# Kernel optimization log

Measured on AMD Instinct MI355X. Metric: run time of the kernel, lower is better.

## Reference

```python
import math
import jax
import jax.numpy as jnp
from jax import lax
import numpy as np

D_MODEL = 1024
BATCH = 16
SEQ = 2048
DEPTH = 2

CTX_LEN = 256
GRID_W = 64
N_BRANCHES = 4
BRANCH_WIDTH = 512
POOL_WIDTH = 512
POOL_GROUP = 128
POOL_WINDOWS = (2, 4, 8, 16)
SSD_HEADS = 8
SSD_HEADDIM = 64
SSD_INNER = SSD_HEADS * SSD_HEADDIM
SSD_GROUPS = 2
SSD_STATE = 64
SSD_XBC = SSD_INNER + 2 * SSD_GROUPS * SSD_STATE
SSD_CONV = 5
SSD_CHUNK = 128
DIFF_HEADS = 4
DIFF_DK = 64
DIFF_DV = 2 * DIFF_DK
DIFF_QK_WIDTH = DIFF_HEADS * 2 * DIFF_DK
DIFF_V_WIDTH = DIFF_HEADS * DIFF_DV
ATTN_BLOCK = 128
ROPE_BASE = 10000.0
SGU_WIDTH = 512
SGU_GROUPS = 4
SGU_GROUP_W = SGU_WIDTH // SGU_GROUPS
SGU_CHUNK = 128
N_EXPERTS = 16
EXPERT_FF = 512
EC_CAPACITY_FACTOR = 2
LN_EPS = 1e-5
ALPHA = (2 * DEPTH) ** 0.25
BETA = (8 * DEPTH) ** -0.25
PROJ_WIDTHS = (POOL_WIDTH, SSD_INNER, SSD_XBC, 2 * SSD_HEADS, DIFF_QK_WIDTH, DIFF_QK_WIDTH, DIFF_V_WIDTH, 2 * SGU_WIDTH)
IN_COLS = sum(PROJ_WIDTHS)


def layer_norm(x, g, b):
    xf = x.astype(jnp.float32)
    mu = jnp.mean(xf, axis=-1, keepdims=True)
    var = jnp.mean(jnp.square(xf - mu), axis=-1, keepdims=True)
    return ((xf - mu) * lax.rsqrt(var + LN_EPS) * g + b).astype(x.dtype)


def rms_norm(xf, g):
    return xf * lax.rsqrt(jnp.mean(jnp.square(xf), axis=-1, keepdims=True) + LN_EPS) * g


def modulate(x, shift, scale):
    return x * (1 + scale) + shift


def flip(t):
    return jnp.flip(t, axis=1)


def pool_mix(xp, pool_w, pool_scale):
    bsz, n, _ = xp.shape
    xf = xp.astype(jnp.float32)
    cs = jnp.concatenate([jnp.zeros((bsz, 1, POOL_WIDTH), jnp.float32), jnp.cumsum(xf, axis=1)], axis=1)
    t = jnp.arange(n)
    outs = []
    for g, w in enumerate(POOL_WINDOWS):
        lo = jnp.clip(t - w // 2, 0, n)
        hi = jnp.clip(t + w // 2, 0, n)
        csg = cs[:, :, g * POOL_GROUP:(g + 1) * POOL_GROUP]
        mean = (csg[:, hi] - csg[:, lo]) / (hi - lo).astype(jnp.float32)[None, :, None]
        outs.append(mean - xf[:, :, g * POOL_GROUP:(g + 1) * POOL_GROUP])
    pooled = jnp.stack(outs, axis=2).astype(xp.dtype)
    mixed = jnp.einsum('bngc,gcd->bngd', pooled, pool_w).reshape(bsz, n, POOL_WIDTH)
    return mixed * pool_scale


def depthwise_conv(x, w, b):
    ch = x.shape[-1]
    y = lax.conv_general_dilated(x, w[:, None, :].astype(x.dtype), window_strides=(1,),
                                 padding=[(SSD_CONV // 2, SSD_CONV // 2)],
                                 dimension_numbers=('NWC', 'WIO', 'NWC'), feature_group_count=ch)
    return y + b


def ssd_prep(xbc, dt_raw, conv_w, conv_b, dt_bias):
    bsz, n, _ = xbc.shape
    xbc = jax.nn.silu(depthwise_conv(xbc, conv_w, conv_b))
    xs, bm, cm = jnp.split(xbc, [SSD_INNER, SSD_INNER + SSD_GROUPS * SSD_STATE], axis=-1)
    dt = jax.nn.softplus(dt_raw.astype(jnp.float32).reshape(bsz, n, 2, SSD_HEADS) + dt_bias.astype(jnp.float32))
    return (xs.reshape(bsz, n, SSD_HEADS, SSD_HEADDIM),
            bm.reshape(bsz, n, SSD_GROUPS, SSD_STATE),
            cm.reshape(bsz, n, SSD_GROUPS, SSD_STATE),
            dt[:, :, 0], dt[:, :, 1])


def ssd_chunked(x, dt, a_neg, bmat, cmat, init_state, with_output):
    f32 = jnp.float32
    bsz, n, nh, hp = x.shape
    nc = n // SSD_CHUNK
    rep = nh // SSD_GROUPS
    xdt = (x.astype(f32) * dt[..., None]).reshape(bsz, nc, SSD_CHUNK, nh, hp)
    a_cs = jnp.cumsum((dt * a_neg).reshape(bsz, nc, SSD_CHUNK, nh).transpose(0, 3, 1, 2), axis=-1)
    bh = jnp.repeat(bmat.astype(f32), rep, axis=2).reshape(bsz, nc, SSD_CHUNK, nh, SSD_STATE)
    ch = jnp.repeat(cmat.astype(f32), rep, axis=2).reshape(bsz, nc, SSD_CHUNK, nh, SSD_STATE)
    decay_to_end = jnp.exp(a_cs[..., -1:] - a_cs)
    chunk_states = jnp.einsum('bclhn,bhcl,bclhp->bchpn', bh, decay_to_end, xdt)
    chunk_decay = jnp.exp(a_cs[..., -1])

    def carry_step(state, inp):
        s_k, d_k = inp
        return state * d_k[:, :, None, None] + s_k, state

    final, entering = lax.scan(carry_step, init_state,
                               (jnp.moveaxis(chunk_states, 1, 0), jnp.moveaxis(chunk_decay, 2, 0)))
    if not with_output:
        return None, final
    entering = jnp.moveaxis(entering, 0, 1)
    seg = a_cs[..., :, None] - a_cs[..., None, :]
    lower = jnp.tril(jnp.ones((SSD_CHUNK, SSD_CHUNK), dtype=bool))
    lmat = jnp.exp(jnp.where(lower, seg, -jnp.inf))
    scores = jnp.einsum('bclhn,bcshn->bhcls', ch, bh) * lmat
    y = (jnp.einsum('bhcls,bcshp->bclhp', scores, xdt)
         + jnp.einsum('bclhn,bchpn,bhcl->bclhp', ch, entering, jnp.exp(a_cs)))
    return y.reshape(bsz, n, nh, hp), final


def ssd_finish(y_f, y_b, xs, z, d_skip, g):
    bsz, n = z.shape[:2]
    y = y_f + y_b + d_skip.astype(jnp.float32)[:, None] * xs.astype(jnp.float32)
    y = y.reshape(bsz, n, SSD_INNER) * jax.nn.silu(z.astype(jnp.float32))
    return rms_norm(y, g.astype(jnp.float32)).astype(z.dtype)


def rotate(x, pos):
    half = x.shape[-1] // 2
    inv = ROPE_BASE ** (-jnp.arange(half, dtype=jnp.float32) / half)
    ang = pos.astype(jnp.float32)[:, None] * inv
    cos = jnp.cos(ang)[None, :, None, :]
    sin = jnp.sin(ang)[None, :, None, :]
    xf = x.astype(jnp.float32)
    x1, x2 = xf[..., :half], xf[..., half:]
    return jnp.concatenate([x1 * cos - x2 * sin, x1 * sin + x2 * cos], axis=-1).astype(x.dtype)


def axial_rope(x, rows, cols):
    half = x.shape[-1] // 2
    return jnp.concatenate([rotate(x[..., :half], rows), rotate(x[..., half:], cols)], axis=-1)


def diff_heads(q, rows, cols, use_rope):
    bsz, n, _ = q.shape
    q = q.reshape(bsz, n, DIFF_HEADS * 2, DIFF_DK)
    if use_rope:
        q = axial_rope(q, rows, cols)
    q = q.reshape(bsz, n, DIFF_HEADS, 2, DIFF_DK).transpose(0, 2, 3, 1, 4)
    return q[:, :, 0], q[:, :, 1]


def value_heads(v):
    bsz, n, _ = v.shape
    return v.reshape(bsz, n, DIFF_HEADS, DIFF_DV).transpose(0, 2, 1, 3)


def diff_attend(q1, q2, k1, k2, v, lam):
    scale = DIFF_DK ** -0.5
    s1 = jnp.einsum('bhqd,bhkd->bhqk', q1, k1).astype(jnp.float32) * scale
    s2 = jnp.einsum('bhqd,bhkd->bhqk', q2, k2).astype(jnp.float32) * scale
    a = jax.nn.softmax(s1, axis=-1) - lam * jax.nn.softmax(s2, axis=-1)
    return jnp.einsum('bhqk,bhkd->bhqd', a.astype(v.dtype), v)


def blocked_diff_attention(q1, q2, k1, k2, v, lam):
    bsz, nh, n, dk = q1.shape
    nb = n // ATTN_BLOCK

    def blocks(q):
        return q.reshape(bsz, nh, nb, ATTN_BLOCK, dk).transpose(2, 0, 1, 3, 4)

    out = lax.map(lambda qq: diff_attend(qq[0], qq[1], k1, k2, v, lam), (blocks(q1), blocks(q2)))
    return out.transpose(1, 2, 0, 3, 4).reshape(bsz, nh, n, DIFF_DV)


def diff_head_norm(o, g, lam_init):
    bsz, nh, n, dv = o.shape
    of = rms_norm(o.astype(jnp.float32), g.astype(jnp.float32)) * (1.0 - lam_init)
    return of.transpose(0, 2, 1, 3).reshape(bsz, n, nh * dv).astype(o.dtype)


def spatial_gating(uv, ln_g, ln_b, w_s, b_s):
    bsz, n, _ = uv.shape
    u, v = jnp.split(jax.nn.gelu(uv), 2, axis=-1)
    v = layer_norm(v, ln_g, ln_b)
    vg = v.reshape(bsz, n // SGU_CHUNK, SGU_CHUNK, SGU_GROUPS, SGU_GROUP_W)
    vm = jnp.einsum('gpq,bcqgd->bcpgd', w_s, vg) + b_s.T[None, None, :, :, None]
    return u * vm.reshape(bsz, n, SGU_WIDTH)


def merge_branches(h, branches, w_gate, w_branch, w_out):
    acc = jax.nn.sigmoid(h @ w_gate[0]) * (branches[0] @ w_branch[0])
    for k in range(1, N_BRANCHES):
        acc = acc + jax.nn.sigmoid(h @ w_gate[k]) * (branches[k] @ w_branch[k])
    return acc @ w_out


def token_mixer(h_lat, h_ctx, rows, cols, layer_idx, need_ctx, w_in, conv_w, conv_b, a_log, dt_bias,
                ssd_d, ssd_norm_g, diff_lambda, diff_norm_g, pool_w, pool_scale, sgu_ln_g, sgu_ln_b,
                sgu_w, sgu_b, w_gate, w_branch, w_out):
    offsets = np.cumsum(PROJ_WIDTHS)[:-1].tolist()
    pool_l, z_l, xbc_l, dt_l, q_l, k_l, v_l, uv_l = jnp.split(h_lat @ w_in, offsets, axis=-1)
    pool_c, z_c, xbc_c, dt_c, q_c, k_c, v_c, uv_c = jnp.split(h_ctx @ w_in, offsets, axis=-1)

    y_pool_l = pool_mix(pool_l, pool_w, pool_scale)

    a_neg = -jnp.exp(a_log.astype(jnp.float32))
    xs_c, bm_c, cm_c, dtf_c, dtb_c = ssd_prep(xbc_c, dt_c, conv_w, conv_b, dt_bias)
    zero = jnp.zeros((h_ctx.shape[0], SSD_HEADS, SSD_HEADDIM, SSD_STATE), jnp.float32)
    yf_c, sf_c = ssd_chunked(xs_c, dtf_c, a_neg[0], bm_c, cm_c, zero, need_ctx)
    yb_c, sb_c = ssd_chunked(flip(xs_c), flip(dtb_c), a_neg[1], flip(bm_c), flip(cm_c), zero, need_ctx)
    xs_l, bm_l, cm_l, dtf_l, dtb_l = ssd_prep(xbc_l, dt_l, conv_w, conv_b, dt_bias)
    yf_l, _ = ssd_chunked(xs_l, dtf_l, a_neg[0], bm_l, cm_l, sf_c, True)
    yb_l, _ = ssd_chunked(flip(xs_l), flip(dtb_l), a_neg[1], flip(bm_l), flip(cm_l), sb_c, True)
    y_ssd_l = ssd_finish(yf_l, flip(yb_l), xs_l, z_l, ssd_d, ssd_norm_g)

    lam_init = 0.8 - 0.6 * math.exp(-0.3 * layer_idx)
    dl = diff_lambda.astype(jnp.float32)
    lam = jnp.exp(jnp.sum(dl[0] * dl[1])) - jnp.exp(jnp.sum(dl[2] * dl[3])) + lam_init
    q1_l, q2_l = diff_heads(q_l, rows, cols, True)
    k1_l, k2_l = diff_heads(k_l, rows, cols, True)
    k1_c, k2_c = diff_heads(k_c, rows, cols, False)
    vh_l, vh_c = value_heads(v_l), value_heads(v_c)
    k1_all = jnp.concatenate([k1_l, k1_c], axis=2)
    k2_all = jnp.concatenate([k2_l, k2_c], axis=2)
    v_all = jnp.concatenate([vh_l, vh_c], axis=2)
    y_diff_l = diff_head_norm(blocked_diff_attention(q1_l, q2_l, k1_all, k2_all, v_all, lam), diff_norm_g, lam_init)

    y_sgu_l = spatial_gating(uv_l, sgu_ln_g, sgu_ln_b, sgu_w, sgu_b)

    y_lat = merge_branches(h_lat, (y_pool_l, y_ssd_l, y_diff_l, y_sgu_l), w_gate, w_branch, w_out)
# ... rest of the reference not shown
```

## Files before the change

kernel.hip:

```cpp
#include <hip/hip_runtime.h>
#include <hip/hip_cooperative_groups.h>
#include <cstdio>
#include <cstdint>
namespace cg = cooperative_groups;

typedef unsigned short u16;
using bf16x8 = __attribute__((ext_vector_type(8))) short;
using bf16x4 = __attribute__((ext_vector_type(4))) short;
using f32x4 = __attribute__((ext_vector_type(4))) float;
using u32x4 = __attribute__((ext_vector_type(4))) unsigned;

#define DI __device__ __forceinline__
#define MFMA16(a, b, c) __builtin_amdgcn_mfma_f32_16x16x32_bf16((a), (b), (c), 0, 0, 0)

constexpr int NB = 16, SEQ = 2048, CTXL = 256, SP = 2304, NTOK = NB * SP, DM = 1024;
constexpr int HROWS = 8 * SP;
constexpr int INC = 4368, INP = 4480;
constexpr int NFFN_LAT = 65536, NFFN_ALL = 73728;
constexpr float LN_EPS = 1e-5f;
constexpr float ALPHA = 1.41421356237309515f;
constexpr int SMEM_BYTES = 81920;
constexpr int NPHASE = 2 + 2 * (2 * 4 + 7);


constexpr size_t al256(size_t x) { return (x + 255) & ~(size_t)255; }
constexpr size_t U_ = (size_t)NTOK * 512 * 2;
constexpr size_t OFF_WinT = 0;
constexpr size_t OFF_WgT = OFF_WinT + al256((size_t)2 * INP * 1024 * 2);
constexpr size_t OFF_WbT = OFF_WgT + al256((size_t)2 * 4 * 1024 * 1024 * 2);
constexpr size_t OFF_WoT = OFF_WbT + al256((size_t)2 * 4 * 1024 * 512 * 2);
constexpr size_t OFF_poolT = OFF_WoT + al256((size_t)2 * 1024 * 1024 * 2);
constexpr size_t OFF_sguW = OFF_poolT + al256((size_t)2 * 4 * 128 * 128 * 2);
constexpr size_t OFF_mod = OFF_sguW + al256((size_t)2 * 4 * 128 * 128 * 2);
constexpr size_t OFF_rope = OFF_mod + al256((size_t)2 * 17 * 6144 * 4);
constexpr size_t OFF_lamv = OFF_rope + al256(64 * 16 * 2 * 4);
constexpr size_t OFF_bar = OFF_lamv + 256;
constexpr size_t OFF_aff = OFF_bar + 32768;
constexpr size_t OFF_rank = OFF_aff + al256((size_t)NTOK * 16 * 4);
constexpr size_t OFF_ssq = OFF_rank + al256((size_t)NTOK * 16 * 4);
constexpr size_t OFF_tokidx = OFF_ssq + al256((size_t)NTOK * 8 * 4);
constexpr size_t OFF_gatev = OFF_tokidx + al256((size_t)NFFN_ALL * 4);
constexpr size_t OFF_dtbuf = OFF_gatev + al256((size_t)NFFN_ALL * 4);
constexpr size_t OFF_decay = OFF_dtbuf + al256((size_t)HROWS * 16 * 4);
constexpr size_t OFF_H = OFF_decay + al256((size_t)8 * 2 * 8 * 18 * 4);
constexpr size_t OFF_Y = OFF_H + 2 * U_;
constexpr size_t OFF_o1 = OFF_Y;
constexpr size_t OFF_cstate = OFF_Y + U_ / 2;
constexpr size_t OFF_enter = OFF_Y + U_ / 2 + U_;
constexpr size_t OFF_RM = OFF_Y + 2 * U_;
constexpr size_t OFF_xp = OFF_RM;
constexpr size_t OFF_z = OFF_xp + U_ / 2;
constexpr size_t OFF_xbc = OFF_z + U_ / 2;
constexpr size_t OFF_q = OFF_xbc + (U_ / 4) * 3;
constexpr size_t OFF_k = OFF_q + U_ / 2;
constexpr size_t OFF_vT = OFF_k + U_ / 2;
constexpr size_t OFF_gvT = OFF_vT + U_ / 2;
constexpr size_t OFF_br0 = OFF_gvT + U_ / 2;
constexpr size_t OFF_br1 = OFF_br0 + U_;
constexpr size_t OFF_br2 = OFF_br1 + U_;
constexpr size_t OFF_br3 = OFF_br2 + U_;
constexpr size_t OFF_acc = OFF_RM;
constexpr size_t OFF_W13T = OFF_RM;
constexpr size_t OFF_W2T = OFF_W13T + (size_t)16 * 1024 * 1024 * 2;
constexpr size_t OFF_hid = OFF_W2T + (size_t)16 * 1024 * 512 * 2;
constexpr size_t OFF_ye = OFF_hid + (size_t)NFFN_ALL * 512 * 2;
constexpr size_t WS_MIX_END = OFF_br3 + U_;
constexpr size_t WS_FFN_END = OFF_ye + (size_t)NFFN_ALL * 1024 * 2;
constexpr size_t WS_NEED = WS_MIX_END > WS_FFN_END ? WS_MIX_END : WS_FFN_END;

struct Params {
  const float *x, *c, *ctx, *c_ctx, *w_mod, *b_mod, *w_in, *conv_w, *conv_b, *a_log, *dt_bias, *ssd_d, *ssd_norm_g,
      *diff_lambda, *diff_norm_g, *pool_w, *pool_scale, *sgu_ln_g, *sgu_ln_b, *sgu_w, *sgu_b, *w_gate, *w_branch, *w_out,
      *ln1_g, *ln1_b, *w_router, *w1, *w3, *w2, *ln2_g, *ln2_b;
  float* out;
  char* ws;
};

DI int TID() { int t = (int)__builtin_amdgcn_workitem_id_x(); asm volatile("" : "+v"(t)); return t; }
typedef __bf16 bf2_t __attribute__((ext_vector_type(2)));
typedef float f2_t __attribute__((ext_vector_type(2)));
typedef unsigned u32x2 __attribute__((ext_vector_type(2)));
DI unsigned pack2(float a, float b) { f2_t v = {a, b}; return __builtin_bit_cast(unsigned, __builtin_convertvector(v, bf2_t)); }
DI u16 f2bf(float x) { return (u16)(pack2(x, 0.f) & 0xffffu); }
DI float bf2f(u16 v) { return __uint_as_float(((unsigned)v) << 16); }
DI float sigmoidf_(float x) { return __builtin_amdgcn_rcpf(1.f + __expf(-x)); }
DI float siluf_(float x) { return x * __builtin_amdgcn_rcpf(1.f + __expf(-x)); }
DI float geluf_(float x) { float y = 0.7978845608028654f * (x + 0.044715f * x * x * x); float t = 1.f - 2.f * __builtin_amdgcn_rcpf(__expf(2.f * y) + 1.f); return 0.5f * x * (1.f + t); }
DI float softplusf_(float x) { return x > 20.f ? x : log1pf(__expf(x)); }
DI bf16x4 pack4(float a, float b, float c, float d) { u32x2 r = {pack2(a, b), pack2(c, d)}; return __builtin_bit_cast(bf16x4, r); }
DI bf16x4 pack4v(f32x4 v) { return pack4(v[0], v[1], v[2], v[3]); }
DI float wave_sum(float v) { for (int o = 32; o > 0; o >>= 1) v += __shfl_xor(v, o); return v; }

template <int MI, int NI, bool SWAP, bool LOWREG = false>
DI void mma_lds(const u16* As, int lda, const u16* Bs, int ldb, int ksteps, f32x4 (&acc)[MI][NI], int fr, int fq) {
  for (int ks = 0; ks < ksteps; ++ks) {
    if (LOWREG) __builtin_amdgcn_sched_barrier(0);
    bf16x8 a[MI], b[NI];
#pragma unroll
    for (int m = 0; m < MI; ++m) a[m] = *(const bf16x8*)(As + (m * 16 + fr) * lda + ks * 32 + fq * 8);
#pragma unroll
    for (int n = 0; n < NI; ++n) b[n] = *(const bf16x8*)(Bs + (n * 16 + fr) * ldb + ks * 32 + fq * 8);
#pragma unroll
    for (int m = 0; m < MI; ++m)
#pragma unroll
      for (int n = 0; n < NI; ++n) acc[m][n] = SWAP ? MFMA16(b[n], a[m], acc[m][n]) : MFMA16(a[m], b[n], acc[m][n]);
  }
}

constexpr int LDT = 72;
template <int NI, bool SWAP, bool GATHER, bool PF2 = true>
DI void gemm_main(const u16* __restrict__ A, int lda, const int* __restrict__ aidx, int arow0, const u16* __restrict__ Bt, int ldb, int brow0,
                  int K, f32x4 (&acc)[4][NI], u16* smem) {
  constexpr int BN = NI * 32;
  constexpr int NBL = BN / 32;
  const int tid = TID(), wave = tid >> 6, lane = tid & 63, fr = lane & 15, fq = lane >> 4;
  const int wr = wave >> 1, wc = wave & 1;
  u16* As = smem;
// ... 275 lines not shown
    const float* md = ((float*)(P.ws + OFF_mod)) + ((size_t)l * 17 + (lat ? s : 16)) * 6144;
    float m3[16], m4[16];
    load_row_f32(md + 3 * 1024, lane, m3); load_row_f32(md + 4 * 1024, lane, m4);
#pragma unroll
    for (int i = 0; i < 16; ++i) v[i] = v[i] * (1.f + m4[i]) + m3[i];
    store_row_bf16(((u16*)(P.ws + OFF_H)) + (size_t)row * DM, lane, v);
    float lg[16];
#pragma unroll
    for (int e = 0; e < 16; ++e) {
      float a = 0.f;
#pragma unroll
      for (int k = 0; k < 4; ++k) {
        float4 w = *(const float4*)(wT + e * 1024 + lane * 4 + 256 * k);
        a += v[4 * k] * w.x + v[4 * k + 1] * w.y + v[4 * k + 2] * w.z + v[4 * k + 3] * w.w;
      }
      lg[e] = a;
    }
#pragma unroll
    for (int e = 0; e < 16; ++e) lg[e] = wave_sum(lg[e]);
    float mx = lg[0];
#pragma unroll
    for (int e = 1; e < 16; ++e) mx = fmaxf(mx, lg[e]);
    float sum = 0.f;
#pragma unroll
    for (int e = 0; e < 16; ++e) { lg[e] = expf(lg[e] - mx); sum += lg[e]; }
    float inv = 1.f / sum;
    if (lane < 16) {
      float mine = 0.f;
#pragma unroll
      for (int e = 0; e < 16; ++e) if (lane == e) mine = lg[e];
      ((float*)(P.ws + OFF_aff))[(size_t)row * 16 + lane] = mine * inv;
    }
  }
  for (int it = blockIdx.x; it < 16 * 384; it += gridDim.x) ffn_cvt_item(P, l, it, smem);
}

DI int block_excl_scan(int v, int* red, int tid, int& total) {
  const int lane = tid & 63, wave = tid >> 6;
  int inc = v;
#pragma unroll
  for (int o = 1; o < 64; o <<= 1) { int t = __shfl_up(inc, o); if (lane >= o) inc += t; }
  __syncthreads();
  if (lane == 63) red[wave] = inc;
  __syncthreads();
  int base = 0;
#pragma unroll
  for (int w = 0; w < 4; ++w) { int t = red[w]; if (w < wave) base += t; }
  total = red[0] + red[1] + red[2] + red[3];
  return base + inc - v;
}

DI void phase_topk(const Params& P, int l, char* smem) {
  const bool last = (l == 1);
  const int tid = TID();
  unsigned* keys = (unsigned*)smem;
  int* red = (int*)(smem + 8192);
  const int nitems = last ? 256 : 512;
  for (int it = blockIdx.x; it < nitems; it += gridDim.x) {
    const bool isctx = it >= 256;
    const int se = it & 255, s = se >> 4, e = se & 15;
    const int n = isctx ? CTXL : SEQ, cap = isctx ? 32 : 256;
    const int row0 = s * SP + (isctx ? SEQ : 0);
    const int per = n >> 8;
    __syncthreads();
    for (int i = tid; i < n; i += 256) keys[i] = __float_as_uint(((float*)(P.ws + OFF_aff))[(size_t)(row0 + i) * 16 + e]);
    __syncthreads();
    unsigned kv[8];
#pragma unroll
    for (int j = 0; j < 8; ++j) kv[j] = (j < per) ? keys[tid * per + j] : 0u;
    unsigned prefix = 0u;
    int krem = cap;
    for (int bit = 31; bit >= 0; --bit) {
      const unsigned himask = (bit == 31) ? 0u : (0xFFFFFFFFu << (bit + 1));
      const unsigned want = prefix | (1u << bit);
      int c = 0;
#pragma unroll
      for (int j = 0; j < 8; ++j) c += (j < per && ((kv[j] & (himask | (1u << bit))) == want)) ? 1 : 0;
      c = (int)wave_sum((float)c);
      __syncthreads();
      if ((tid & 63) == 0) red[tid >> 6] = c;
      __syncthreads();
      const int cnt = red[0] + red[1] + red[2] + red[3];
      if (cnt >= krem) prefix = want; else krem -= cnt;
    }
    const unsigned T = prefix;
    int cgt = 0, ceq = 0;
#pragma unroll
    for (int j = 0; j < 8; ++j) if (j < per) { cgt += kv[j] > T ? 1 : 0; ceq += kv[j] == T ? 1 : 0; }
    int tot_gt, tot_eq, tot_sel;
    (void)block_excl_scan(cgt, red, tid, tot_gt);
// ... 337 lines not shown
      *(u32x4*)(vp) = rv[0]; *(u32x4*)(vp + 8) = rv[1]; *(u32x4*)(vp + 16) = rv[2]; *(u32x4*)(vp + 24) = rv[3];
    };
    gloadK(0); gloadV(0);
    __syncthreads();
    sstore(0);
    __syncthreads();
    for (int t = 0; t < nkt; ++t) {
      const int cur = t & 1;
      if (t + 1 < nkt) gloadK(t + 1);
      const u16* Kc = Ks + cur * KT;
      const u16* Vc = Vs + cur * VT;
      f32x4 st[4][2];
#pragma unroll
      for (int k4 = 0; k4 < 4; ++k4) { st[k4][0] = f32x4{0.f, 0.f, 0.f, 0.f}; st[k4][1] = f32x4{0.f, 0.f, 0.f, 0.f}; }
#pragma unroll
      for (int k4 = 0; k4 < 4; ++k4)
#pragma unroll
        for (int ks = 0; ks < 2; ++ks) {
          bf16x8 a = *(const bf16x8*)(Kc + (k4 * 16 + fr) * LDT + ks * 32 + fq * 8);
          st[k4][0] = MFMA16(a, qf[0][ks], st[k4][0]);
          st[k4][1] = MFMA16(a, qf[1][ks], st[k4][1]);
          if (ks == 1 && (k4 & 1)) __builtin_amdgcn_sched_barrier(0);
        }
      __builtin_amdgcn_sched_barrier(0);
#pragma unroll
      for (int qb = 0; qb < 2; ++qb) {
        float mx = -INFINITY;
#pragma unroll
        for (int k4 = 0; k4 < 4; ++k4)
#pragma unroll
          for (int j = 0; j < 4; ++j) mx = fmaxf(mx, st[k4][qb][j]);
        mx = fmaxf(mx, __shfl_xor(mx, 16));
        mx = fmaxf(mx, __shfl_xor(mx, 32));
        float mnew = fmaxf(mrow[qb], mx);
        float alpha = __builtin_amdgcn_exp2f((mrow[qb] - mnew) * LOG2E);
        mrow[qb] = mnew;
        float moff = mnew * LOG2E;
        float ps = 0.f;
#pragma unroll
        for (int k4 = 0; k4 < 4; ++k4)
#pragma unroll
          for (int j = 0; j < 4; ++j) { float pv = __builtin_amdgcn_exp2f(st[k4][qb][j] * LOG2E - moff); st[k4][qb][j] = pv; ps += pv; }
        lrow[qb] = lrow[qb] * alpha + ps;
#pragma unroll
        for (int d = 0; d < 8; ++d) { ot[d][qb][0] *= alpha; ot[d][qb][1] *= alpha; ot[d][qb][2] *= alpha; ot[d][qb][3] *= alpha; }
      }
      __builtin_amdgcn_sched_barrier(0);
      if (t + 1 < nkt) gloadV(t + 1);
#pragma unroll
      for (int ks2 = 0; ks2 < 2; ++ks2) {
        bf16x8 pf[2];
#pragma unroll
        for (int qb = 0; qb < 2; ++qb) {
          bf16x4 lo = pack4v(st[2 * ks2][qb]), hi = pack4v(st[2 * ks2 + 1][qb]);
          pf[qb] = __builtin_shufflevector(lo, hi, 0, 1, 2, 3, 4, 5, 6, 7);
        }
#pragma unroll
        for (int d = 0; d < 8; ++d) {
          const u16* vp = Vc + (d * 16 + fr) * LDT + ks2 * 32 + fq * 4;
          bf16x4 lo = *(const bf16x4*)vp, hi = *(const bf16x4*)(vp + 16);
          bf16x8 a = __builtin_shufflevector(lo, hi, 0, 1, 2, 3, 4, 5, 6, 7);
          ot[d][0] = MFMA16(a, pf[0], ot[d][0]);
          ot[d][1] = MFMA16(a, pf[1], ot[d][1]);
          if ((d & 3) == 3) __builtin_amdgcn_sched_barrier(0);
        }
      }
      if (t + 1 < nkt) sstore(cur ^ 1);
      __syncthreads();
    }
#pragma unroll
    for (int qb = 0; qb < 2; ++qb) {
      float lt = lrow[qb];
      lt += __shfl_xor(lt, 16);
      lt += __shfl_xor(lt, 32);
      float inv = 1.f / lt;
      size_t hrow = (size_t)(hrow_q0 + qb * 16 + fr);
      if (sub == 0) {
#pragma unroll
// ... 47 lines not shown
      v = v * __builtin_amdgcn_rcpf(1.f + __expf(-v));
      const int tok = tok0 + ii;
      if (scale) v *= scale[tok];
      if (TRANS) dst[cl * ld + tok] = f2bf(v); else dst[tok * ld + cl] = f2bf(v);
    }
  }
}

DI void ssd_scalars(const Params& P, int l, int hrow0, int h, int dir, float* dts, float* S, float* tmp) {
  const int tid = TID();
  const float aneg = -expf(P.a_log[l * 16 + dir * 8 + h]);
  float a = 0.f, inc = 0.f;
  if (tid < 128) {
    float raw = ((float*)(P.ws + OFF_dtbuf))[(size_t)(hrow0 + tid) * 16 + dir * 8 + h] + P.dt_bias[l * 16 + dir * 8 + h];
    float dt = softplusf_(raw);
    dts[tid] = dt;
    a = dt * aneg;
    inc = a;
    const int lane = tid & 63;
#pragma unroll
    for (int o = 1; o < 64; o <<= 1) { float t = __shfl_up(inc, o); if (lane >= o) inc += t; }
    if (lane == 63) tmp[tid >> 6] = inc;
  }
  __syncthreads();
  if (tid < 128) {
    const float t0 = tmp[0], t1 = tmp[1];
    const float pre = inc + (tid >= 64 ? t0 : 0.f);
    S[tid] = (dir == 0) ? pre : (t0 + t1) - pre + a;
  }
  __syncthreads();
}

constexpr int SSD_STATE_STRIDE = 18 * 4096;
DI void ssd_state_item(const Params& P, int l, int hb, int item, char* smem) {
  const int tid = TID(), wave = tid >> 6, lane = tid & 63, fr = lane & 15, fq = lane >> 4;
  const int dir = item & 1, h = (item >> 1) & 7, jp = (item >> 4) % 18, bl = (item >> 4) / 18;
  const bool lat = jp < 16;
  const int n = lat ? SEQ : CTXL;
  const int p0 = lat ? jp * 128 : (jp - 16) * 128;
  const int seqbase = bl * SP + (lat ? 0 : SEQ);
  const int hrow0 = bl * SP + jp * 128;
  u16* At = (u16*)smem;
  u16* Bt = At + 64 * LDK;
  float* dts = (float*)(Bt + 64 * LDK);
  float* S = dts + 128;
  float* wgt = S + 128;
  __syncthreads();
  ssd_scalars(P, l, hrow0, h, dir, dts, S, wgt);
  const float total = (dir == 0) ? S[127] : S[0];
  __syncthreads();
  if (tid < 128) wgt[tid] = dts[tid] * __expf(total - S[tid]);
  __syncthreads();
  const u16* xb = ((u16*)(P.ws + OFF_xbc)) + (size_t)seqbase * 768;
  conv_stage<true>(P, l, xb, h * 64, n, p0, At, LDK, wgt);
  conv_stage<true>(P, l, xb, 512 + (h >> 2) * 64, n, p0, Bt, LDK, nullptr);
  __syncthreads();
  const int wr = wave >> 1, wc = wave & 1;
  f32x4 acc[2][2];
#pragma unroll
  for (int m = 0; m < 2; ++m) { acc[m][0] = f32x4{0.f, 0.f, 0.f, 0.f}; acc[m][1] = f32x4{0.f, 0.f, 0.f, 0.f}; }
  mma_lds<2, 2, false>(At + wr * 32 * LDK, LDK, Bt + wc * 32 * LDK, LDK, 4, acc, fr, fq);
  float* cs = ((float*)(P.ws + OFF_cstate)) + (((size_t)(bl * 2 + dir) * 8 + h) * 18 + jp) * 4096;
#pragma unroll
  for (int m = 0; m < 2; ++m)
#pragma unroll
    for (int nn = 0; nn < 2; ++nn)
#pragma unroll
      for (int j = 0; j < 4; ++j) cs[(wr * 32 + m * 16 + fq * 4 + j) * 64 + wc * 32 + nn * 16 + fr] = acc[m][nn][j];
  if (tid == 0) ((float*)(P.ws + OFF_decay))[((bl * 2 + dir) * 8 + h) * 18 + jp] = __expf(total);
}

DI void phase_carry(const Params& P) {
  const int total = 8 * 2 * 8 * 4096;
  for (int idx = blockIdx.x * 256 + TID(); idx < total; idx += gridDim.x * 256) {
    int pn = idx & 4095, bdh = idx >> 12;
    int dir = (bdh >> 3) & 1;
    const float* __restrict__ cs = ((const float*)(P.ws + OFF_cstate)) + (size_t)bdh * SSD_STATE_STRIDE + pn;
    u16* __restrict__ en = ((u16*)(P.ws + OFF_enter)) + (size_t)bdh * SSD_STATE_STRIDE + pn;
    const float* __restrict__ dc = ((const float*)(P.ws + OFF_decay)) + bdh * 18;
    float cv[18], dv[18];
#pragma unroll
    for (int jp = 0; jp < 18; ++jp) { cv[jp] = cs[(size_t)jp * 4096]; dv[jp] = dc[jp]; }
    float state = 0.f;
    if (dir == 0) {
#pragma unroll
      for (int st = 0; st < 18; ++st) {
        const int jp = st < 2 ? 16 + st : st - 2;
        en[(size_t)jp * 4096] = f2bf(state);
        state = state * dv[jp] + cv[jp];
      }
    } else {
#pragma unroll
      for (int st = 0; st < 18; ++st) {
        const int jp = 17 - st;
        en[(size_t)jp * 4096] = f2bf(state);
        state = state * dv[jp] + cv[jp];
      }
    }
  }
}

DI void ssd_out_item(const Params& P, int l, int hb, int item, char* smem) {
  const int tid = TID(), wave = tid >> 6, lane = tid & 63, fr = lane & 15, fq = lane >> 4;
  const int h = item & 7, jp = (item >> 3) % 18, bl = (item >> 3) / 18;
  const bool lat = jp < 16;
  const int n = lat ? SEQ : CTXL;
  const int p0 = lat ? jp * 128 : (jp - 16) * 128;
  const int seqbase = bl * SP + (lat ? 0 : SEQ);
  const int hrow0 = bl * SP + jp * 128;
  u16* Cs = (u16*)smem;
  u16* xT = Cs + 128 * LDT;
  u16* Et = xT + 64 * LDK;
  u16* Un = Et + 64 * LDT;
  float* fs = (float*)(Un + 128 * LDK);
  float* dts = fs;
  float* S = fs + 128;
  float* tmp = fs + 256;
  const int grp = h >> 2;
  __syncthreads();
  const u16* xb = ((u16*)(P.ws + OFF_xbc)) + (size_t)seqbase * 768;
  conv_stage<false>(P, l, xb, 640 + grp * 64, n, p0, Cs, LDT, nullptr);
  conv_stage<false>(P, l, xb, 512 + grp * 64, n, p0, Un, LDT, nullptr);
  conv_stage<true>(P, l, xb, h * 64, n, p0, xT, LDK, nullptr);
  __syncthreads();
  f32x4 cb[2][8];
#pragma unroll
  for (int m = 0; m < 2; ++m)
#pragma unroll
    for (int nn = 0; nn < 8; ++nn) cb[m][nn] = f32x4{0.f, 0.f, 0.f, 0.f};
  mma_lds<2, 8, false>(Cs + wave * 32 * LDT, LDT, Un, LDT, 2, cb, fr, fq);
  f32x4 yacc[2][4];
#pragma unroll
  for (int m = 0; m < 2; ++m)
#pragma unroll
    for (int nn = 0; nn < 4; ++nn) yacc[m][nn] = f32x4{0.f, 0.f, 0.f, 0.f};
#pragma unroll 1
  for (int dir = 0; dir < 2; ++dir) {
    __syncthreads();
    ssd_scalars(P, l, hrow0, h, dir, dts, S, tmp);
#pragma unroll
    for (int m = 0; m < 2; ++m)
#pragma unroll
      for (int j = 0; j < 4; ++j) {
        int lrow = wave * 32 + m * 16 + fq * 4 + j;
        float Sl = S[lrow];
#pragma unroll
        for (int nn = 0; nn < 8; ++nn) {
          int s = nn * 16 + fr;
          bool ok = dir == 0 ? (s <= lrow) : (s >= lrow);
          float coef = ok ? __expf(Sl - S[s]) * dts[s] : 0.f;
          Un[lrow * LDK + s] = f2bf(cb[m][nn][j] * coef);
        }
      }
    {
      const u16* en = ((u16*)(P.ws + OFF_enter)) + (((size_t)(bl * 2 + dir) * 8 + h) * 18 + jp) * 4096;
      for (int cid = tid; cid < 512; cid += 256) {
// ... 16 lines not shown
      for (int nn = 0; nn < 4; ++nn)
#pragma unroll
        for (int j = 0; j < 4; ++j) yacc[m][nn][j] += e * yi[m][nn][j];
    }
  }
  const float dsk = P.ssd_d[l * 8 + h];
  const float* gn = P.ssd_norm_g + l * 512 + h * 64;
#pragma unroll
  for (int m = 0; m < 2; ++m) {
    int lrow = wave * 32 + m * 16 + fr;
    float ss = 0.f;
#pragma unroll
    for (int nn = 0; nn < 4; ++nn) {
      int pc = nn * 16 + fq * 4;
      bf16x4 zz = *(const bf16x4*)(((u16*)(P.ws + OFF_z)) + (size_t)(hrow0 + lrow) * 512 + h * 64 + pc);
      float4 g4 = *(const float4*)(gn + pc);
      float gg[4] = {g4.x, g4.y, g4.z, g4.w};
      float o[4];
#pragma unroll
      for (int j = 0; j < 4; ++j) {
        float y = yacc[m][nn][j] + dsk * bf2f(xT[(pc + j) * LDK + lrow]);
        y *= siluf_(bf2f((u16)zz[j]));
        ss += y * y;
        o[j] = y * gg[j];
      }
      *(bf16x4*)(((u16*)(P.ws + OFF_br1)) + ((size_t)hb * HROWS + hrow0 + lrow) * 512 + h * 64 + pc) = pack4(o[0], o[1], o[2], o[3]);
    }
    ss += __shfl_xor(ss, 16);
    ss += __shfl_xor(ss, 32);
    if (fq == 0) ((float*)(P.ws + OFF_ssq))[((size_t)hb * HROWS + hrow0 + lrow) * 8 + h] = ss;
  }
}

DI float bflo(unsigned p) { return __uint_as_float(p << 16); }
DI float bfhi(unsigned p) { return __uint_as_float(p & 0xffff0000u); }

DI void merge_tile(const Params& P, int l, int mt, int nt, char* smem) {
  const int row0 = mt * 128;
#pragma unroll 1
  for (int kq = 0; kq < 4; ++kq) {
    unsigned gp[4][4][2];
    {
      f32x4 g[4][4];
      zero_acc<4>(g);
      gemm_main<4, true, false, true>(((u16*)(P.ws + OFF_H)), DM, nullptr, row0, ((u16*)(P.ws + OFF_WgT)) + ((size_t)l * 4 + kq) * 1024 * 1024, 1024, nt * 128, 1024, g, (u16*)smem);
#pragma unroll
      for (int m = 0; m < 4; ++m)
#pragma unroll
        for (int n = 0; n < 4; ++n) {
          gp[m][n][0] = pack2(sigmoidf_(g[m][n][0]), sigmoidf_(g[m][n][1]));
          gp[m][n][1] = pack2(sigmoidf_(g[m][n][2]), sigmoidf_(g[m][n][3]));
        }
    }
    f32x4 bb[4][4];
    zero_acc<4>(bb);
    const u16* br = ((u16*)(P.ws + OFF_br0)) + (size_t)kq * (U_ / 2);
    gemm_main<4, true, false, false>(br, 512, nullptr, row0, ((u16*)(P.ws + OFF_WbT)) + ((size_t)l * 4 + kq) * 1024 * 512, 512, nt * 128, 512, bb, (u16*)smem);
    const int tid = TID(), wave = tid >> 6, lane = tid & 63, fr = lane & 15, fq = lane >> 4;
    const int wr = wave >> 1, wc = wave & 1;
#pragma unroll
    for (int m = 0; m < 4; ++m) {
      const int r = row0 + wr * 64 + m * 16 + fr;
      float rs = 1.f;
      if (kq == 1) {
        const float* sq = ((float*)(P.ws + OFF_ssq)) + (size_t)r * 8;
        float4 a = *(const float4*)sq, b = *(const float4*)(sq + 4);
        rs = rsqrtf((a.x + a.y + a.z + a.w + b.x + b.y + b.z + b.w) * (1.f / 512.f) + LN_EPS);
      }
// ... 71 lines not shown
  }
}

DI void phase_ffn2(const Params& P, int l, char* smem, int ph) {
  const bool last = (l == 1);
  const int tid = TID(), wave = tid >> 6, lane = tid & 63, fr = lane & 15, fq = lane >> 4;
  const int wr = wave >> 1, wc = wave & 1;
  const int nmt = last ? 512 : 576;
  for (;;) {
    const int it = wq_next(wq_ctr(P, ph), smem);
    if (it >= nmt * 8) break;
    int mt = it / 8, nt = it % 8;
    int R0 = mt * 128;
    int e = R0 < NFFN_LAT ? (R0 >> 8) & 15 : (R0 - NFFN_LAT) >> 9;
    f32x4 acc[4][4];
    zero_acc<4>(acc);
    gemm_main<4, true, false>(((u16*)(P.ws + OFF_hid)), 512, nullptr, R0, ((u16*)(P.ws + OFF_W2T)) + (size_t)e * 1024 * 512, 512, nt * 128, 512, acc, (u16*)smem);
#pragma unroll
    for (int m = 0; m < 4; ++m) {
      int r = R0 + wr * 64 + m * 16 + fr;
      float gt = ((float*)(P.ws + OFF_gatev))[r];
#pragma unroll
      for (int n = 0; n < 4; ++n) {
        int c = nt * 128 + wc * 64 + n * 16 + fq * 4;
        f32x4 v = acc[m][n];
        *(bf16x4*)(((u16*)(P.ws + OFF_ye)) + (size_t)r * DM + c) = pack4(v[0] * gt, v[1] * gt, v[2] * gt, v[3] * gt);
      }
    }
  }
}

DI void phase_mix2(const Params& P, int l, int hb, char* smem, int ph) {
  const bool last = (l == 1);
  const int nA = 576, nG = 144, nS = 2304, nP = 576;
  for (;;) {
    const int it = wq_next(wq_ctr(P, ph), smem);
    if (it >= nA + nG + nS + nP) break;
    if (it < nA) {
      if (last && (it % 18) >= 16) continue;
      attn_item(P, l, hb, it, smem);
    } else if (it < nA + nG) {
      const int mt = it - nA;
      if (last && (mt % 18) >= 16) continue;
      sgu_item(P, l, hb, mt, smem);
    } else if (it < nA + nG + nS) {
      ssd_state_item(P, l, hb, it - nA - nG, smem);
    } else {
      const int t = it - nA - nG - nS;
      const int mt = t >> 2, g = t & 3;
      if (last && (mt % 18) >= 16) continue;
      pool_item(P, l, hb, mt, g, smem);
    }
  }
}

DI void phase_ssd_out(const Params& P, int l, int hb, char* smem, int ph) {
  const bool last = (l == 1);
  for (;;) {
    const int it = wq_next(wq_ctr(P, ph), smem);
    if (it >= 8 * 18 * 8) break;
    int jp = (it >> 3) % 18;
    if (last && jp >= 16) continue;
    ssd_out_item(P, l, hb, it, smem);
  }
}

#define XB_TMO      128
// ... 63 lines not shown
        }
    }
    __syncthreads();
}


template <bool COOP>
__global__ void __launch_bounds__(256, 2) mk_forward(Params P, int ph_begin, int ph_end) {
  __shared__ __attribute__((aligned(16))) char smem[SMEM_BYTES];
  int ph = 0;
  volatile LAS unsigned* xbst = (volatile LAS unsigned*)(smem + SMEM_BYTES - 16);
  XcdBarrier xb;
  if (COOP) {
    if (__builtin_amdgcn_workitem_id_x() == 0) { xbst[0] = 0u; xbst[1] = 0u; xbst[2] = 0u; xbst[3] = 0u; }
    __syncthreads();
    xb = xcd_barrier_post((unsigned*)(P.ws + OFF_bar), xbst);
  }
#define PHASE(code)                                         \
  {                                                         \
    if (ph >= ph_begin && ph < ph_end) { code; }            \
    ++ph;                                                   \
    if (COOP && ph > ph_begin && ph < ph_end) {             \
      if (ph == 1) cg::this_grid().sync();                  \
      else xcd_barrier(xb);                                 \
    }                                                       \
  }
  PHASE(phase_prologue(P, smem));
  PHASE(phase_h0(P));
#pragma unroll 1
  for (int l = 0; l < 2; ++l) {
#pragma unroll 1
    for (int hb = 0; hb < 2; ++hb) {
      PHASE(phase_proj(P, l, hb, smem, ph));
      PHASE(phase_mix2(P, l, hb, smem, ph));
      PHASE(phase_carry(P));
      PHASE(phase_ssd_out(P, l, hb, smem, ph));
    }
    PHASE(phase_merge(P, l, smem, ph));
    PHASE(phase_outproj(P, l, smem, ph));
    PHASE(phase_ln1(P, l, smem));
    PHASE(phase_topk(P, l, smem));
    PHASE(phase_ffn1(P, l, smem, ph));
    PHASE(phase_ffn2(P, l, smem, ph));
    PHASE(phase_ln2(P, l));
  }
#undef PHASE
}

#ifndef MK_COOP
#define MK_COOP 1
#endif

extern "C" void kernel_launch(void* const* d_in, const int* in_sizes, int n_in, void* d_out, int out_size, void* d_ws, size_t ws_size,
                              hipStream_t stream) {
  Params p{};
  const float* const* in = (const float* const*)d_in;
  p.x = in[0]; p.c = in[1]; p.ctx = in[2]; p.c_ctx = in[3]; p.w_mod = in[4]; p.b_mod = in[5]; p.w_in = in[6]; p.conv_w = in[7];
  p.conv_b = in[8]; p.a_log = in[9]; p.dt_bias = in[10]; p.ssd_d = in[11]; p.ssd_norm_g = in[12]; p.diff_lambda = in[13];
  p.diff_norm_g = in[14]; p.pool_w = in[15]; p.pool_scale = in[16]; p.sgu_ln_g = in[17]; p.sgu_ln_b = in[18]; p.sgu_w = in[19];
  p.sgu_b = in[20]; p.w_gate = in[21]; p.w_branch = in[22]; p.w_out = in[23]; p.ln1_g = in[24]; p.ln1_b = in[25]; p.w_router = in[26];
  p.w1 = in[27]; p.w3 = in[28]; p.w2 = in[29]; p.ln2_g = in[30]; p.ln2_b = in[31];
  p.out = (float*)d_out;
  p.ws = (char*)d_ws;
  if (WS_NEED > ws_size) { fprintf(stderr, "workspace too small: need %zu have %zu\n", (size_t)WS_NEED, ws_size); return; }

  static int grid_blocks = 0;
// ... 21 lines not shown
```

Baseline: 7.183 ms.

## Precompute SSD conv outputs once, merge state directions, lazy softmax rescale, bf16 chunk states

Adds a new SSD prep phase that runs the depthwise conv once per tile and stores the x, B and C slabs (plus a transposed B) to workspace. The state and output items now load these instead of recomputing the conv, and each state item handles both scan directions while reusing the loaded x and B. Chunk states are stored as bf16 instead of fp32. Attention now rescales the running max only when it grows by more than a threshold, skipping the alpha multiplies when no lane in the wave needs them. The FFN weight conversion also moves into the topk phase with reversed block order. Costs are an extra grid barrier and phase, more workspace traffic, and lower precision for the carried states.

```diff
diff --git a/kernel.hip b/kernel.hip
--- a/kernel.hip
+++ b/kernel.hip
@@ -20,7 +20,7 @@
 constexpr float LN_EPS = 1e-5f;
 constexpr float ALPHA = 1.41421356237309515f;
 constexpr int SMEM_BYTES = 81920;
-constexpr int NPHASE = 2 + 2 * (2 * 4 + 7);
+constexpr int NPHASE = 2 + 2 * (2 * 5 + 7);
 
 
 constexpr size_t al256(size_t x) { return (x + 255) & ~(size_t)255; }
@@ -44,13 +44,17 @@
 constexpr size_t OFF_decay = OFF_dtbuf + al256((size_t)HROWS * 16 * 4);
 constexpr size_t OFF_H = OFF_decay + al256((size_t)8 * 2 * 8 * 18 * 4);
 constexpr size_t OFF_Y = OFF_H + 2 * U_;
-constexpr size_t OFF_o1 = OFF_Y;
+constexpr size_t OFF_xsT = OFF_Y;
 constexpr size_t OFF_cstate = OFF_Y + U_ / 2;
-constexpr size_t OFF_enter = OFF_Y + U_ / 2 + U_;
+constexpr size_t OFF_enter = OFF_Y + U_;
+constexpr size_t OFF_bm = OFF_Y + U_ + U_ / 2;
+constexpr size_t OFF_cm = OFF_bm + U_ / 8;
+constexpr size_t OFF_bmT = OFF_cm + U_ / 8;
 constexpr size_t OFF_RM = OFF_Y + 2 * U_;
 constexpr size_t OFF_xp = OFF_RM;
 constexpr size_t OFF_z = OFF_xp + U_ / 2;
 constexpr size_t OFF_xbc = OFF_z + U_ / 2;
+constexpr size_t OFF_o1 = OFF_xbc;
 constexpr size_t OFF_q = OFF_xbc + (U_ / 4) * 3;
 constexpr size_t OFF_k = OFF_q + U_ / 2;
 constexpr size_t OFF_vT = OFF_k + U_ / 2;
@@ -83,6 +87,8 @@
 DI unsigned pack2(float a, float b) { f2_t v = {a, b}; return __builtin_bit_cast(unsigned, __builtin_convertvector(v, bf2_t)); }
 DI u16 f2bf(float x) { return (u16)(pack2(x, 0.f) & 0xffffu); }
 DI float bf2f(u16 v) { return __uint_as_float(((unsigned)v) << 16); }
+DI float bflo(unsigned p) { return __uint_as_float(p << 16); }
+DI float bfhi(unsigned p) { return __uint_as_float(p & 0xffff0000u); }
 DI float sigmoidf_(float x) { return __builtin_amdgcn_rcpf(1.f + __expf(-x)); }
 DI float siluf_(float x) { return x * __builtin_amdgcn_rcpf(1.f + __expf(-x)); }
 DI float geluf_(float x) { float y = 0.7978845608028654f * (x + 0.044715f * x * x * x); float t = 1.f - 2.f * __builtin_amdgcn_rcpf(__expf(2.f * y) + 1.f); return 0.5f * x * (1.f + t); }
@@ -424,7 +430,6 @@
       ((float*)(P.ws + OFF_aff))[(size_t)row * 16 + lane] = mine * inv;
     }
   }
-  for (int it = blockIdx.x; it < 16 * 384; it += gridDim.x) ffn_cvt_item(P, l, it, smem);
 }
 
 DI int block_excl_scan(int v, int* red, int tid, int& total) {
@@ -448,6 +453,7 @@
   unsigned* keys = (unsigned*)smem;
   int* red = (int*)(smem + 8192);
   const int nitems = last ? 256 : 512;
+  for (int it = gridDim.x - 1 - blockIdx.x; it < 16 * 384; it += gridDim.x) ffn_cvt_item(P, l, it, smem);
   for (int it = blockIdx.x; it < nitems; it += gridDim.x) {
     const bool isctx = it >= 256;
     const int se = it & 255, s = se >> 4, e = se & 15;
@@ -851,18 +857,22 @@
           for (int j = 0; j < 4; ++j) mx = fmaxf(mx, st[k4][qb][j]);
         mx = fmaxf(mx, __shfl_xor(mx, 16));
         mx = fmaxf(mx, __shfl_xor(mx, 32));
-        float mnew = fmaxf(mrow[qb], mx);
-        float alpha = __builtin_amdgcn_exp2f((mrow[qb] - mnew) * LOG2E);
+        const bool upd = mx > mrow[qb] + 5.5f;
+        const float mnew = upd ? mx : mrow[qb];
+        const float moff = mnew * LOG2E;
+        float ps = 0.f;
+#pragma unroll
+        for (int k4 = 0; k4 < 4; ++k4)
+#pragma unroll
+          for (int j = 0; j < 4; ++j) { float pv = __builtin_amdgcn_exp2f(st[k4][qb][j] * LOG2E - moff); st[k4][qb][j] = pv; ps += pv; }
+        if (__builtin_amdgcn_ballot_w64(upd) != 0ull) {
+          const float alpha = __builtin_amdgcn_exp2f((mrow[qb] - mnew) * LOG2E);
+          lrow[qb] *= alpha;
+#pragma unroll
+          for (int d = 0; d < 8; ++d) { ot[d][qb][0] *= alpha; ot[d][qb][1] *= alpha; ot[d][qb][2] *= alpha; ot[d][qb][3] *= alpha; }
+        }
         mrow[qb] = mnew;
-        float moff = mnew * LOG2E;
-        float ps = 0.f;
-#pragma unroll
-        for (int k4 = 0; k4 < 4; ++k4)
-#pragma unroll
-          for (int j = 0; j < 4; ++j) { float pv = __builtin_amdgcn_exp2f(st[k4][qb][j] * LOG2E - moff); st[k4][qb][j] = pv; ps += pv; }
-        lrow[qb] = lrow[qb] * alpha + ps;
-#pragma unroll
-        for (int d = 0; d < 8; ++d) { ot[d][qb][0] *= alpha; ot[d][qb][1] *= alpha; ot[d][qb][2] *= alpha; ot[d][qb][3] *= alpha; }
+        lrow[qb] += ps;
       }
       __builtin_amdgcn_sched_barrier(0);
       if (t + 1 < nkt) gloadV(t + 1);
@@ -976,13 +986,46 @@
 }
 
 constexpr int SSD_STATE_STRIDE = 18 * 4096;
-DI void ssd_state_item(const Params& P, int l, int hb, int item, char* smem) {
-  const int tid = TID(), wave = tid >> 6, lane = tid & 63, fr = lane & 15, fq = lane >> 4;
-  const int dir = item & 1, h = (item >> 1) & 7, jp = (item >> 4) % 18, bl = (item >> 4) / 18;
+
+DI void ssd_prep_item(const Params& P, int l, int hb, int mt, int slab, char* smem) {
+  const int tid = TID();
+  const int jp = mt % 18, bl = mt / 18;
   const bool lat = jp < 16;
   const int n = lat ? SEQ : CTXL;
   const int p0 = lat ? jp * 128 : (jp - 16) * 128;
   const int seqbase = bl * SP + (lat ? 0 : SEQ);
+  const int hrow0 = bl * SP + jp * 128;
+  u16* T = (u16*)smem;
+  u16* Rm = T + 64 * LDK;
+  __syncthreads();
+  const u16* xb = ((u16*)(P.ws + OFF_xbc)) + (size_t)seqbase * 768;
+  if (slab < 10) conv_stage<true>(P, l, xb, slab * 64, n, p0, T, LDK, nullptr);
+  if (slab >= 8) conv_stage<false>(P, l, xb, slab * 64, n, p0, Rm, LDT, nullptr);
+  __syncthreads();
+  if (slab < 10) {
+    u16* dst = slab < 8 ? ((u16*)(P.ws + OFF_xsT)) + ((size_t)mt * 512 + slab * 64) * 128 : ((u16*)(P.ws + OFF_bmT)) + ((size_t)mt * 128 + (slab - 8) * 64) * 128;
+#pragma unroll
+    for (int i = 0; i < 4; ++i) { int cid = tid + 256 * i; int r = cid >> 4, c8 = (cid & 15) * 8; *(u32x4*)(dst + (size_t)r * 128 + c8) = *(const u32x4*)(T + r * LDK + c8); }
+  }
+  if (slab >= 8) {
+    u16* dst = (slab < 10 ? ((u16*)(P.ws + OFF_bm)) + (slab - 8) * 64 : ((u16*)(P.ws + OFF_cm)) + (slab - 10) * 64) + (size_t)hrow0 * 128;
+#pragma unroll
+    for (int i = 0; i < 4; ++i) { int cid = tid + 256 * i; int r = cid >> 3, c8 = (cid & 7) * 8; *(u32x4*)(dst + (size_t)r * 128 + c8) = *(const u32x4*)(Rm + r * LDT + c8); }
+  }
+}
+
+DI void phase_ssd_prep(const Params& P, int l, int hb, char* smem, int ph) {
+  for (;;) {
+    const int it = wq_next(wq_ctr(P, ph), smem);
+    if (it >= 144 * 12) break;
+    ssd_prep_item(P, l, hb, it / 12, it % 12, smem);
+  }
+}
+
+DI void ssd_state_item(const Params& P, int l, int hb, int item, char* smem) {
+  const int tid = TID(), wave = tid >> 6, lane = tid & 63, fr = lane & 15, fq = lane >> 4;
+  const int h = item & 7, jp = (item >> 3) % 18, bl = (item >> 3) / 18;
+  const int mt = bl * 18 + jp;
   const int hrow0 = bl * SP + jp * 128;
   u16* At = (u16*)smem;
   u16* Bt = At + 64 * LDK;
@@ -990,28 +1033,45 @@
   float* S = dts + 128;
   float* wgt = S + 128;
   __syncthreads();
-  ssd_scalars(P, l, hrow0, h, dir, dts, S, wgt);
-  const float total = (dir == 0) ? S[127] : S[0];
-  __syncthreads();
-  if (tid < 128) wgt[tid] = dts[tid] * __expf(total - S[tid]);
-  __syncthreads();
-  const u16* xb = ((u16*)(P.ws + OFF_xbc)) + (size_t)seqbase * 768;
-  conv_stage<true>(P, l, xb, h * 64, n, p0, At, LDK, wgt);
-  conv_stage<true>(P, l, xb, 512 + (h >> 2) * 64, n, p0, Bt, LDK, nullptr);
-  __syncthreads();
+  u32x4 xr[4];
+  {
+    const u16* bsrc = ((u16*)(P.ws + OFF_bmT)) + ((size_t)mt * 128 + (h >> 2) * 64) * 128;
+    const u16* xsrc = ((u16*)(P.ws + OFF_xsT)) + ((size_t)mt * 512 + h * 64) * 128;
+#pragma unroll
+    for (int i = 0; i < 4; ++i) {
+      int cid = tid + 256 * i; int r = cid >> 4, c8 = (cid & 15) * 8;
+      *(u32x4*)(Bt + r * LDK + c8) = *(const u32x4*)(bsrc + (size_t)r * 128 + c8);
+      xr[i] = *(const u32x4*)(xsrc + (size_t)r * 128 + c8);
+    }
+  }
   const int wr = wave >> 1, wc = wave & 1;
-  f32x4 acc[2][2];
-#pragma unroll
-  for (int m = 0; m < 2; ++m) { acc[m][0] = f32x4{0.f, 0.f, 0.f, 0.f}; acc[m][1] = f32x4{0.f, 0.f, 0.f, 0.f}; }
-  mma_lds<2, 2, false>(At + wr * 32 * LDK, LDK, Bt + wc * 32 * LDK, LDK, 4, acc, fr, fq);
-  float* cs = ((float*)(P.ws + OFF_cstate)) + (((size_t)(bl * 2 + dir) * 8 + h) * 18 + jp) * 4096;
-#pragma unroll
-  for (int m = 0; m < 2; ++m)
-#pragma unroll
-    for (int nn = 0; nn < 2; ++nn)
-#pragma unroll
-      for (int j = 0; j < 4; ++j) cs[(wr * 32 + m * 16 + fq * 4 + j) * 64 + wc * 32 + nn * 16 + fr] = acc[m][nn][j];
-  if (tid == 0) ((float*)(P.ws + OFF_decay))[((bl * 2 + dir) * 8 + h) * 18 + jp] = __expf(total);
+#pragma unroll 1
+  for (int dir = 0; dir < 2; ++dir) {
+    ssd_scalars(P, l, hrow0, h, dir, dts, S, wgt);
+    const float total = (dir == 0) ? S[127] : S[0];
+    __syncthreads();
+    if (tid < 128) wgt[tid] = dts[tid] * __expf(total - S[tid]);
+    __syncthreads();
+#pragma unroll
+    for (int i = 0; i < 4; ++i) {
+      int cid = tid + 256 * i; int r = cid >> 4, c8 = (cid & 15) * 8;
+      u32x4 o;
+#pragma unroll
+      for (int e2 = 0; e2 < 4; ++e2) o[e2] = pack2(bflo(xr[i][e2]) * wgt[c8 + 2 * e2], bfhi(xr[i][e2]) * wgt[c8 + 2 * e2 + 1]);
+      *(u32x4*)(At + r * LDK + c8) = o;
+    }
+    __syncthreads();
+    f32x4 acc[2][2];
+#pragma unroll
+    for (int m = 0; m < 2; ++m) { acc[m][0] = f32x4{0.f, 0.f, 0.f, 0.f}; acc[m][1] = f32x4{0.f, 0.f, 0.f, 0.f}; }
+    mma_lds<2, 2, true>(At + wr * 32 * LDK, LDK, Bt + wc * 32 * LDK, LDK, 4, acc, fr, fq);
+    u16* cs = ((u16*)(P.ws + OFF_cstate)) + (((size_t)(bl * 2 + dir) * 8 + h) * 18 + jp) * 4096;
+#pragma unroll
+    for (int m = 0; m < 2; ++m)
+#pragma unroll
+      for (int nn = 0; nn < 2; ++nn) *(bf16x4*)(cs + (wr * 32 + m * 16 + fr) * 64 + wc * 32 + nn * 16 + fq * 4) = pack4v(acc[m][nn]);
+    if (tid == 0) ((float*)(P.ws + OFF_decay))[((bl * 2 + dir) * 8 + h) * 18 + jp] = __expf(total);
+  }
 }
 
 DI void phase_carry(const Params& P) {
@@ -1019,12 +1079,12 @@
   for (int idx = blockIdx.x * 256 + TID(); idx < total; idx += gridDim.x * 256) {
     int pn = idx & 4095, bdh = idx >> 12;
     int dir = (bdh >> 3) & 1;
-    const float* __restrict__ cs = ((const float*)(P.ws + OFF_cstate)) + (size_t)bdh * SSD_STATE_STRIDE + pn;
+    const u16* __restrict__ cs = ((const u16*)(P.ws + OFF_cstate)) + (size_t)bdh * SSD_STATE_STRIDE + pn;
     u16* __restrict__ en = ((u16*)(P.ws + OFF_enter)) + (size_t)bdh * SSD_STATE_STRIDE + pn;
     const float* __restrict__ dc = ((const float*)(P.ws + OFF_decay)) + bdh * 18;
     float cv[18], dv[18];
 #pragma unroll
-    for (int jp = 0; jp < 18; ++jp) { cv[jp] = cs[(size_t)jp * 4096]; dv[jp] = dc[jp]; }
+    for (int jp = 0; jp < 18; ++jp) { cv[jp] = bf2f(cs[(size_t)jp * 4096]); dv[jp] = dc[jp]; }
     float state = 0.f;
     if (dir == 0) {
 #pragma unroll
@@ -1062,10 +1122,21 @@
   float* tmp = fs + 256;
   const int grp = h >> 2;
   __syncthreads();
-  const u16* xb = ((u16*)(P.ws + OFF_xbc)) + (size_t)seqbase * 768;
-  conv_stage<false>(P, l, xb, 640 + grp * 64, n, p0, Cs, LDT, nullptr);
-  conv_stage<false>(P, l, xb, 512 + grp * 64, n, p0, Un, LDT, nullptr);
-  conv_stage<true>(P, l, xb, h * 64, n, p0, xT, LDK, nullptr);
+  {
+    const int mt = bl * 18 + jp;
+    const u16* csrc = ((u16*)(P.ws + OFF_cm)) + (size_t)hrow0 * 128 + grp * 64;
+    const u16* bsrc = ((u16*)(P.ws + OFF_bm)) + (size_t)hrow0 * 128 + grp * 64;
+    const u16* xsrc = ((u16*)(P.ws + OFF_xsT)) + ((size_t)mt * 512 + h * 64) * 128;
+#pragma unroll
+    for (int i = 0; i < 4; ++i) {
+      int cid = tid + 256 * i;
+      int r = cid >> 3, c8 = (cid & 7) * 8;
+      *(u32x4*)(Cs + r * LDT + c8) = *(const u32x4*)(csrc + (size_t)r * 128 + c8);
+      *(u32x4*)(Un + r * LDT + c8) = *(const u32x4*)(bsrc + (size_t)r * 128 + c8);
+      int r2 = cid >> 4, c82 = (cid & 15) * 8;
+      *(u32x4*)(xT + r2 * LDK + c82) = *(const u32x4*)(xsrc + (size_t)r2 * 128 + c82);
+    }
+  }
   __syncthreads();
   f32x4 cb[2][8];
 #pragma unroll
@@ -1148,8 +1219,6 @@
   }
 }
 
-DI float bflo(unsigned p) { return __uint_as_float(p << 16); }
-DI float bfhi(unsigned p) { return __uint_as_float(p & 0xffff0000u); }
 
 DI void merge_tile(const Params& P, int l, int mt, int nt, char* smem) {
   const int row0 = mt * 128;
@@ -1287,7 +1356,7 @@
 
 DI void phase_mix2(const Params& P, int l, int hb, char* smem, int ph) {
   const bool last = (l == 1);
-  const int nA = 576, nG = 144, nS = 2304, nP = 576;
+  const int nA = 576, nG = 144, nS = 1152, nP = 576;
   for (;;) {
     const int it = wq_next(wq_ctr(P, ph), smem);
     if (it >= nA + nG + nS + nP) break;
@@ -1417,6 +1486,7 @@
 #pragma unroll 1
     for (int hb = 0; hb < 2; ++hb) {
       PHASE(phase_proj(P, l, hb, smem, ph));
+      PHASE(phase_ssd_prep(P, l, hb, smem, ph));
       PHASE(phase_mix2(P, l, hb, smem, ph));
       PHASE(phase_carry(P));
       PHASE(phase_ssd_out(P, l, hb, smem, ph));
```

New measurement: 6.842 ms. 1.05x faster.
